# Optimization experiments

Measured on AMD Instinct MI355X. Metric: run time of the kernel, lower is better.

## Reference

```python
import math
import jax, jax.numpy as jnp
from jax import lax

D_MODEL = 1024
BATCH = 4
SEQ = 8192
DEPTH = 2

PLE_DIM = 256
N_EVEN = (DEPTH + 1) // 2
N_ODD = DEPTH // 2

DA_HEADS = 4
DA_HEAD_DIM = 64
DA_V_DIM = 2 * DA_HEAD_DIM
DA_QK_WIDTH = DA_HEADS * 2 * DA_HEAD_DIM
DA_WIDTH = DA_HEADS * DA_V_DIM

HG_HEADS = 4
HG_KDIM = 128
HG_VDIM = 128
HG_KWIDTH = HG_HEADS * HG_KDIM
HG_WIDTH = HG_HEADS * HG_VDIM
HG_CHUNK = 64

DL_HEADS = 16
DL_HEAD_DIM = D_MODEL // DL_HEADS
DL_PAIRS = ((128, 1), (512, 4), (2048, 16))

FFN_DIM = 4 * D_MODEL
ROPE_THETA = 500000.0
ROT_DIM = 64 // 4
ALPHA = (2 * DEPTH) ** 0.25
BETA = (8 * DEPTH) ** -0.25
LN_EPS = 1e-5
Q_BLOCK = 128


def layer_norm(x, g, b):
    xf = x.astype(jnp.float32)
    mu = jnp.mean(xf, -1, keepdims=True)
    var = jnp.mean(jnp.square(xf - mu), -1, keepdims=True)
    return ((xf - mu) * lax.rsqrt(var + LN_EPS) * g + b).astype(x.dtype)


def rms_norm(x, g):
    xf = x.astype(jnp.float32)
    return (xf * lax.rsqrt(jnp.mean(xf * xf, -1, keepdims=True) + LN_EPS) * g).astype(x.dtype)


def rope_tables(seq):
    inv = ROPE_THETA ** (-jnp.arange(0, ROT_DIM, 2, dtype=jnp.float32) / ROT_DIM)
    ang = jnp.arange(seq, dtype=jnp.float32)[:, None] * inv[None, :]
    return jnp.cos(ang), jnp.sin(ang)


def partial_rope(x, cos, sin):
    half = ROT_DIM // 2
    x1, x2, xp = x[..., :half], x[..., half:ROT_DIM], x[..., ROT_DIM:]
    c, s = cos.astype(x.dtype), sin.astype(x.dtype)
    return jnp.concatenate([x1 * c - x2 * s, x1 * s + x2 * c, xp], axis=-1)


def diff_attention(qa, ka, va, lam_params, sub_g, lam_init, cos, sin):
    B, S = qa.shape[:2]
    q = partial_rope(qa.transpose(0, 2, 3, 1, 4), cos, sin) * (DA_HEAD_DIM ** -0.5)
    k = partial_rope(ka.transpose(0, 2, 3, 1, 4), cos, sin)
    v = va.transpose(0, 2, 1, 3)
    lp = lam_params.astype(jnp.float32)
    lam = jnp.exp(jnp.sum(lp[0] * lp[1])) - jnp.exp(jnp.sum(lp[2] * lp[3])) + lam_init
    nb = S // Q_BLOCK
    qb = q.reshape(B, DA_HEADS, 2, nb, Q_BLOCK, DA_HEAD_DIM).transpose(3, 0, 1, 2, 4, 5)
    kpos = jnp.arange(S)

    def block(args):
        qi, i = args
        s = jnp.einsum('bhcqd,bhckd->bhcqk', qi, k).astype(jnp.float32)
        qpos = i * Q_BLOCK + jnp.arange(Q_BLOCK)
        s = jnp.where(kpos[None, :] <= qpos[:, None], s, -jnp.inf)
        pr = jax.nn.softmax(s, axis=-1)
        a = pr[:, :, 0] - lam * pr[:, :, 1]
        return jnp.einsum('bhqk,bhkd->bhqd', a.astype(v.dtype), v)

    o = lax.map(block, (qb, jnp.arange(nb)))
    o = o.transpose(1, 2, 0, 3, 4).reshape(B, DA_HEADS, S, DA_V_DIM)
    o = rms_norm(o, sub_g) * (1.0 - lam_init)
    return o.transpose(0, 2, 1, 3).reshape(B, S, DA_WIDTH)


def hgrn2(hq, hf, hi, hg, lb, out_g):
    B, S, H, dk = hq.shape
    dv = hi.shape[-1]
    f32 = jnp.float32
    q = jax.nn.silu(hq.astype(f32))
    f = lb + (1.0 - lb) * jax.nn.sigmoid(hf.astype(f32))
    kk = 1.0 - f
    logf = jnp.log(f)
    C = HG_CHUNK
    n = S // C

    def chunks(t):
        return t.reshape(B, n, C, H, t.shape[-1]).transpose(1, 0, 3, 2, 4)

    qc, kc, lc, vc = chunks(q), chunks(kk), chunks(logf), chunks(hi.astype(f32))
    b = jnp.cumsum(lc, axis=-2)
    b_last = b[..., C - 1:C, :]
    b_mid = b[..., C // 2 - 1:C // 2, :]
    a = jnp.einsum('nbhtk,nbhsk->nbhts', qc * jnp.exp(b - b_mid), kc * jnp.exp(b_mid - b))
    a = jnp.where(jnp.tril(jnp.ones((C, C), bool)), a, 0.0)
    o_intra = jnp.einsum('nbhts,nbhsv->nbhtv', a, vc)
    q_out = qc * jnp.exp(b)
    k_st = kc * jnp.exp(b_last - b)
    decay = jnp.exp(b_last[..., 0, :])

    def step(state, xs):
        qo, ks, vv, dc = xs
        o_inter = jnp.einsum('bhtk,bhkv->bhtv', qo, state)
        state = dc[..., None] * state + jnp.einsum('bhsk,bhsv->bhkv', ks, vv)
        return state, o_inter

    s0 = jnp.zeros((B, H, dk, dv), f32)
    _, o_inter = lax.scan(step, s0, (q_out, k_st, vc, decay))
    o = (o_intra + o_inter).transpose(1, 0, 3, 2, 4).reshape(B, S, H, dv)
    o = rms_norm(o, out_g) * jax.nn.silu(hg.astype(f32))
    return o.reshape(B, S, H * dv).astype(hi.dtype)


def even_mixer(x, w_in, w_out, lam_params, sub_g, lb, hg_g, lam_init, cos, sin):
    B, S, _ = x.shape
    h = x @ w_in
    sizes = (DA_QK_WIDTH, DA_QK_WIDTH, DA_WIDTH, HG_KWIDTH, HG_KWIDTH, HG_WIDTH, HG_WIDTH)
    cuts = [sum(sizes[:i + 1]) for i in range(len(sizes) - 1)]
    qa, ka, va, hq, hf, hi, hg = jnp.split(h, cuts, axis=-1)
    o_a = diff_attention(qa.reshape(B, S, DA_HEADS, 2, DA_HEAD_DIM),
                         ka.reshape(B, S, DA_HEADS, 2, DA_HEAD_DIM),
                         va.reshape(B, S, DA_HEADS, DA_V_DIM),
                         lam_params, sub_g, lam_init, cos, sin)
    o_b = hgrn2(hq.reshape(B, S, HG_HEADS, HG_KDIM), hf.reshape(B, S, HG_HEADS, HG_KDIM),
                hi.reshape(B, S, HG_HEADS, HG_VDIM), hg.reshape(B, S, HG_HEADS, HG_VDIM),
                lb.reshape(HG_HEADS, HG_KDIM), hg_g)
    return jnp.concatenate([o_a.astype(x.dtype), o_b.astype(x.dtype)], axis=-1) @ w_out


def dilated_branch(q, k, v, dil, span):
    B, H, S, hd = q.shape
    L = S // dil

    def to_res(t):
        return t.reshape(B, H, L, dil, hd).transpose(0, 1, 3, 2, 4)

    blk = span
    nb = -(-L // blk)
    pad = nb * blk - L

    def padl(t, front):
        return jnp.pad(t, ((0, 0), (0, 0), (0, 0), (front, pad), (0, 0)))

    qp = padl(to_res(q), 0).reshape(B, H, dil, nb, blk, hd)
    kp = padl(to_res(k), blk).reshape(B, H, dil, nb + 1, blk, hd)
    vp = padl(to_res(v), blk).reshape(B, H, dil, nb + 1, blk, hd)
    kw = jnp.concatenate([kp[:, :, :, :-1], kp[:, :, :, 1:]], axis=-2)
    vw = jnp.concatenate([vp[:, :, :, :-1], vp[:, :, :, 1:]], axis=-2)
    s = jnp.einsum('bhrnqd,bhrnkd->bhrnqk', qp, kw).astype(jnp.float32)
    a_idx = jnp.arange(blk)[:, None]
    c_idx = jnp.arange(2 * blk)[None, :]
    dist = blk + a_idx - c_idx
    key_idx = (jnp.arange(nb)[:, None, None] - 1) * blk + c_idx[None]
    valid = (dist >= 0)[None] & (dist <= span)[None] & (key_idx >= 0)
    s = jnp.where(valid, s, -jnp.inf)
    m = jnp.max(s, axis=-1, keepdims=True)
    e = jnp.exp(s - m)
    den = jnp.sum(e, axis=-1)
    o = jnp.einsum('bhrnqk,bhrnkd->bhrnqd', e.astype(v.dtype), vw) / den[..., None].astype(v.dtype)
    lse = m[..., 0] + jnp.log(den)
    o = o.reshape(B, H, dil, nb * blk, hd)[:, :, :, :L].transpose(0, 1, 3, 2, 4).reshape(B, H, S, hd)
    lse = lse.reshape(B, H, dil, nb * blk)[..., :L].transpose(0, 1, 3, 2).reshape(B, H, S)
    return o, lse


def odd_mixer(x, w_in, w_out, cos, sin):
    B, S, D = x.shape
    q, k, v = jnp.split(x @ w_in, 3, axis=-1)

    def heads(t):
        return t.reshape(B, S, DL_HEADS, DL_HEAD_DIM).transpose(0, 2, 1, 3)

    q = partial_rope(heads(q), cos, sin) * (DL_HEAD_DIM ** -0.5)
    k = partial_rope(heads(k), cos, sin)
    v = heads(v)
    outs, lses = [], []
    for (w, d) in DL_PAIRS:
        o, lse = dilated_branch(q, k, v, d, w // d)
        outs.append(o)
        lses.append(lse)
    wts = jax.nn.softmax(jnp.stack(lses, axis=0), axis=0)
    o = jnp.einsum('gbhs,gbhsd->bhsd', wts.astype(v.dtype), jnp.stack(outs, axis=0))
    return o.transpose(0, 2, 1, 3).reshape(B, S, D) @ w_out


def setup_inputs(seed: int = 0) -> dict:
    key = jax.random.key(seed)
    ks = jax.random.split(key, 20)
    f32 = jnp.float32

    def nrm(k, shape, s):
        return jax.random.normal(k, shape, f32) * s

    def gain(k, shape):
        return 1.0 + 0.02 * jax.random.normal(k, shape, f32)

    even_in = 2 * DA_QK_WIDTH + DA_WIDTH + 2 * HG_KWIDTH + 2 * HG_WIDTH
    return {
        "x": nrm(ks[0], (BATCH, SEQ, D_MODEL), 1.0),
        "p": nrm(ks[1], (DEPTH, BATCH, SEQ, PLE_DIM), 1.0),
        "ev_w_in": nrm(ks[2], (N_EVEN, D_MODEL, even_in), D_MODEL ** -0.5),
        "ev_w_out": nrm(ks[3], (N_EVEN, DA_WIDTH + HG_WIDTH, D_MODEL), BETA * (DA_WIDTH + HG_WIDTH) ** -0.5),
        "da_lambda": nrm(ks[4], (N_EVEN, 4, DA_HEAD_DIM), 0.1),
        "da_subln_g": gain(ks[5], (N_EVEN, DA_V_DIM)),
        "hg_lb_logits": nrm(ks[6], (N_EVEN + 1, HG_KWIDTH), 0.1),
        "hg_norm_g": gain(ks[7], (N_EVEN, HG_VDIM)),
        "od_w_in": nrm(ks[8], (N_ODD, D_MODEL, 3 * D_MODEL), D_MODEL ** -0.5),
        "od_w_out": nrm(ks[9], (N_ODD, D_MODEL, D_MODEL), BETA * D_MODEL ** -0.5),
        "ln1_g": gain(ks[10], (DEPTH, D_MODEL)),
        "ln1_b": nrm(ks[11], (DEPTH, D_MODEL), 0.02),
        "ffn_w1": nrm(ks[12], (DEPTH, D_MODEL, FFN_DIM), D_MODEL ** -0.5),
        "ffn_w2": nrm(ks[13], (DEPTH, FFN_DIM, D_MODEL), BETA * FFN_DIM ** -0.5),
        "ln2_g": gain(ks[14], (DEPTH, D_MODEL)),
        "ln2_b": nrm(ks[15], (DEPTH, D_MODEL), 0.02),
        "ple_w_proj": nrm(ks[16], (DEPTH, PLE_DIM, D_MODEL), PLE_DIM ** -0.5),
        "ple_w_gate": nrm(ks[17], (DEPTH, D_MODEL, D_MODEL), D_MODEL ** -0.5),
        "ple_norm_g": gain(ks[18], (DEPTH, D_MODEL)),
    }


def reference(x, p, ev_w_in, ev_w_out, da_lambda, da_subln_g, hg_lb_logits, hg_norm_g,
              od_w_in, od_w_out, ln1_g, ln1_b, ffn_w1, ffn_w2, ln2_g, ln2_b,
              ple_w_proj, ple_w_gate, ple_norm_g):
    S = x.shape[1]
    cos, sin = rope_tables(S)
    lb_all = jnp.cumsum(jax.nn.softmax(hg_lb_logits.astype(jnp.float32), axis=0), axis=0)
    for l in range(DEPTH):
        j = l // 2
        if l % 2 == 0:
            lam_init = 0.8 - 0.6 * math.exp(-0.3 * l)
            mix = even_mixer(x, ev_w_in[j], ev_w_out[j], da_lambda[j], da_subln_g[j],
                             lb_all[j], hg_norm_g[j], lam_init, cos, sin)
        else:
            mix = odd_mixer(x, od_w_in[j], od_w_out[j], cos, sin)
        x = layer_norm(ALPHA * x + mix, ln1_g[l], ln1_b[l])
        hdn = jnp.square(jax.nn.relu(x @ ffn_w1[l]))
        x = layer_norm(ALPHA * x + hdn @ ffn_w2[l], ln2_g[l], ln2_b[l])
        e = rms_norm(p[l] @ ple_w_proj[l], ple_norm_g[l])
        x = x + jax.nn.sigmoid(x @ ple_w_gate[l]) * e
    return x
```

## Files before the change

kernel.hip:

```cpp
#include <hip/hip_runtime.h>
#include <hip/hip_cooperative_groups.h>
#include <cstdio>
#include <cstdint>
namespace cg = cooperative_groups;
namespace pg8 {
#define PG8_LAS __attribute__((address_space(3)))
typedef unsigned short bf16_t;
typedef short bf16x8 __attribute__((ext_vector_type(8)));
typedef float f32x4 __attribute__((ext_vector_type(4)));
typedef unsigned u32x4 __attribute__((ext_vector_type(4)));
constexpr int BM = 256, BK = 64, HALF = 128, HTB = HALF * BK * 2  , STAGE_BYTES = 8 * HTB, NXCD = 8, WGM = 8;

__host__ __device__ __forceinline__ int lds_byte(int r, int c) { const int st = (r >> 4) * 2 + (c >> 5), rr = r & 15, cc = c & 31, ob = rr * 64 + cc * 2; return st * 1024 + (ob ^ (((ob >> 9) & 1) << 5)); }
__host__ __device__ __forceinline__ void stage_rc(int b, int& R, int& C) { const int st = b / 1024, sb = b % 1024, swz = sb ^ (((sb >> 9) & 1) << 5); R = (st >> 1) * 16 + swz / 64; C = (st & 1) * 32 + (swz % 64) / 2; }
__host__ __device__ __forceinline__ int perm32(int rho) { const int n = rho >> 4, i = rho & 15; return 8 * (i >> 2) + 4 * n + (i & 3); }

struct Unit { int pm, pn; };
struct Gemm { const bf16_t* A; const bf16_t* Bt; int M, N, K; };

struct StaticOrder {
    int nM, nN, nwg, G, c;
    __host__ __device__ void init(int M, int N, int G_, int c_) { nM = M / BM; nN = N / BM; nwg = nM * nN; G = G_; c = c_; }
    __host__ __device__ bool next(int i, Unit& u) const {
        const long L = (long)i * G + c; if (L >= nwg) return false;
// ... 268 lines not shown
#pragma unroll
        for (int ai = 0; ai < 2; ++ai)
#pragma unroll
        for (int mp = 0; mp < 2; ++mp) {
            const int rowa = u.pm * BM + ai * HALF + wr * 64 + mp * 32 + fr;
            u32x4 yw[2][2], ew[2][2]; float mu[2], rstd[2], rs[2];
#pragma unroll
            for (int m = 0; m < 2; ++m)
#pragma unroll
                for (int bj = 0; bj < 2; ++bj) { const size_t o2 = (size_t)(rowa + m * 16) * 1024 + col0 + bj * HALF; yw[m][bj] = *(const u32x4*)(yb + o2); ew[m][bj] = *(const u32x4*)(E + o2); }
#pragma unroll
            for (int m = 0; m < 2; ++m) { const int row = rowa + m * 16; const f32x2 sv = *(const f32x2*)(st + 2 * row); rs[m] = rowss[row]; mu[m] = sv.x; rstd[m] = sv.y; }
#pragma unroll
            for (int m = 0; m < 2; ++m) { rs[m] = __builtin_amdgcn_rsqf(rs[m] * (1.0f / 1024.0f) + 1e-5f); mu[m] *= (1.f / 1024.f); rstd[m] = __builtin_amdgcn_rsqf(rstd[m] * (1.f / 1024.f) - mu[m] * mu[m] + 1e-5f); }
#pragma unroll
            for (int bj = 0; bj < 2; ++bj)
#pragma unroll
                for (int n = 0; n < 2; ++n) { const int c = col0 + bj * HALF + n * 4;
                    const f32x4 gv = *(const f32x4*)(gp + c), g2v = *(const f32x4*)(g2 + c), b2v = *(const f32x4*)(b2 + c), c1v = *(const f32x4*)(c1 + c), c2v = *(const f32x4*)(c2 + c);
#pragma unroll
                    for (int m = 0; m < 2; ++m) { const size_t o2 = (size_t)(rowa + m * 16) * 1024 + c;
                        const unsigned y0 = n ? yw[m][bj].z : yw[m][bj].x, y1 = n ? yw[m][bj].w : yw[m][bj].y, e0 = n ? ew[m][bj].z : ew[m][bj].x, e1 = n ? ew[m][bj].w : ew[m][bj].y;
                        const f32x4 yv = {__uint_as_float(y0 << 16), __uint_as_float(y0 & 0xffff0000u), __uint_as_float(y1 << 16), __uint_as_float(y1 & 0xffff0000u)};
                        const f32x4 ef = {__uint_as_float(e0 << 16), __uint_as_float(e0 & 0xffff0000u), __uint_as_float(e1 << 16), __uint_as_float(e1 & 0xffff0000u)};
                        const f32x4 xv = (yv - mu[m]) * rstd[m] * g2v + b2v;
                        const f32x4 a = (acc[ai][bj][2 * mp + m][n] - mu[m] * c1v) * rstd[m] + c2v; f32x4 o;
#pragma unroll
                        for (int e = 0; e < 4; ++e) o[e] = xv[e] + ef[e] * rs[m] * gv[e] * __builtin_amdgcn_rcpf(1.f + __expf(-a[e]));
                        if (x) *(f32x4*)(x + o2) = o;
                        if (xb) { typedef unsigned u32x2v __attribute__((ext_vector_type(2))); u32x2v w; w.x = cvt_pk_bf16(o[0], o[1]); w.y = cvt_pk_bf16(o[2], o[3]); *(u32x2v*)(xb + o2) = w; } } }
            asm volatile("" ::: "memory");
        }
    }
};
}
#define PG8_SP2 true
#define PG8_ALIGN true
#include <hip/hip_bf16.h>
#include <cmath>
namespace attn_body {
using bf16=__hip_bfloat16;
using bf16x8=__attribute__((ext_vector_type(8)))short;
using s16x4=__attribute__((ext_vector_type(4)))short;
using f32x16=__attribute__((ext_vector_type(16)))float;
using u32x4=__attribute__((ext_vector_type(4)))unsigned;
// ... 346 lines not shown
        const float mean = wave_sum(s, lane) * (1.f / 1024.f); float s2 = 0.f;
#pragma unroll
        for (int j = 0; j < 4; ++j) { v[j] = v[j] - mean; s2 += (v[j][0] * v[j][0] + v[j][1] * v[j][1]) + (v[j][2] * v[j][2] + v[j][3] * v[j][3]); }
        const float rstd = 1.f / sqrtf(wave_sum(s2, lane) * (1.f / 1024.f) + LN_EPS);
        v2u* o8 = (v2u*)(XBo + (size_t)m * 1024) + lane;
#pragma unroll
        for (int j = 0; j < 4; ++j) { const f32x4 gv = ((const f32x4*)g)[lane + 64 * j], bv = ((const f32x4*)bta)[lane + 64 * j];
            const f32x4 o = v[j] * rstd * gv + bv; xr[64 * j] = o; v2u w; w.x = pk2(o[0], o[1]); w.y = pk2(o[2], o[3]); o8[64 * j] = w; }
        if (rowss && lane == 0) rowss[m] = 0.f;
        if (prow) { const f32x4 pv = ((const f32x4*)(prow + (size_t)m * 256))[lane]; v2u w; w.x = pk2(pv[0], pv[1]); w.y = pk2(pv[2], pv[3]); ((v2u*)(PBo + (size_t)m * 256))[lane] = w; }
    }
}
__device__ __forceinline__ void p_rows(const float* prow, u16* PBo, int gw, int NGW, int lane) {
    for (int m = gw; m < MTOK; m += NGW) { const f32x4 pv = ((const f32x4*)(prow + (size_t)m * 256))[lane]; v2u w; w.x = pk2(pv[0], pv[1]); w.y = pk2(pv[2], pv[3]); ((v2u*)(PBo + (size_t)m * 256))[lane] = w; }
}
__device__ __forceinline__ void diff_combine(const u16* AUX, u16* MIX, const float* lam_p, const float* subg, int gw, int NGW, int lane) {
    const float s01 = wave_sum(lam_p[lane] * lam_p[64 + lane], lane), s23 = wave_sum(lam_p[128 + lane] * lam_p[192 + lane], lane);
    const float lam = __expf(s01) - __expf(s23) + 0.2f;
    const int h = lane >> 4, d0 = (lane & 15) * 8;
    float gv[8];
#pragma unroll
    for (int e = 0; e < 8; ++e) gv[e] = subg[d0 + e] * 0.8f;
    for (int m = gw; m < MTOK; m += NGW) {
        const v4u a0 = *(const v4u*)(AUX + (size_t)m * 1024 + h * 256 + d0), a1 = *(const v4u*)(AUX + (size_t)m * 1024 + h * 256 + 128 + d0);
        float o[8];
        o[0] = bflo(a0.x) - lam * bflo(a1.x); o[1] = bfhi(a0.x) - lam * bfhi(a1.x); o[2] = bflo(a0.y) - lam * bflo(a1.y); o[3] = bfhi(a0.y) - lam * bfhi(a1.y);
        o[4] = bflo(a0.z) - lam * bflo(a1.z); o[5] = bfhi(a0.z) - lam * bfhi(a1.z); o[6] = bflo(a0.w) - lam * bflo(a1.w); o[7] = bfhi(a0.w) - lam * bfhi(a1.w);
        float ss = 0.f;
#pragma unroll
        for (int e = 0; e < 8; ++e) ss += o[e] * o[e];
// ... 8 lines not shown
constexpr int O_QA = 0, O_KA = O_QA + 64 * P_QA, O_QO = O_KA + 64 * P_QA, O_KST = O_QO + 64 * P_QO, O_V = O_KST + 64 * P_TR, O_OST = O_V + 64 * P_TR, O_TOT = O_OST + 64 * 132 * 4, O_DEC = O_TOT + 2048, O_END = O_DEC + 512;
static_assert(O_END <= 131072, "hgrn lds");
template <bool OUT>
__device__ __forceinline__ void item(LAS unsigned char* L, const u16* __restrict__ H, int it, const float* __restrict__ lbv, float* Send, float* Drun, const float* __restrict__ outg, u16* MIX, const int tid, const float* Sst = nullptr) {
    const int  lane = tid & 63, w = __builtin_amdgcn_readfirstlane(tid >> 6), r = lane & 31, h = lane >> 5;
    const int tt = w & 1, vt = w >> 1;
    const int bh = it >> 4, run = it & 15, b = bh >> 2, hh = bh & 3;
    const int kd = tid & 127, seg = tid >> 7;
    const size_t row0 = (size_t)b * 8192 + (size_t)run * 512;
    const float lb = lbv[hh * 128 + kd];
    LAS float* TOT = (LAS float*)(L + O_TOT); LAS float* DEC = (LAS float*)(L + O_DEC); LAS float* OST = (LAS float*)(L + O_OST);
    f32x16 S[4];
#pragma unroll
    for (int k = 0; k < 4; ++k) S[k] = f32x16{};
    if (OUT && run > 0) {
#pragma unroll
        for (int k = 0; k < 4; ++k)
#pragma unroll
            for (int i = 0; i < 16; ++i) S[k][i] = Sst[((((size_t)it * 4 + vt) * 4 + k) * 16 + i) * 64 + lane];
    }
    float bsum = 0.f;
    u16 nf[16], nq[16]; v4u nv[2];
#define HG_ISSUE(rowc_) do { _Pragma("unroll") for (int i = 0; i < 16; ++i) { const u16* p = H + ((rowc_) + seg * 16 + i) * NIN0 + hh * 128 + kd; nf[i] = p[2048]; if (OUT) nq[i] = p[1536]; } \
        _Pragma("unroll") for (int n = 0; n < 2; ++n) { const int id = tid + 512 * n, t = id >> 4, c = id & 15; nv[n] = *(const v4u*)(H + ((rowc_) + t) * NIN0 + 2560 + hh * 128 + c * 8); } } while (0)
    HG_ISSUE(row0);
    for (int ch = 0; ch < 8; ++ch) {
        const size_t rowc = row0 + ch * 64;
        float fg[16], cs[16], hq[16];
#pragma unroll
        for (int i = 0; i < 16; ++i) { fg[i] = bf2f(nf[i]); if (OUT) hq[i] = bf2f(nq[i]); }
#pragma unroll
        for (int n = 0; n < 2; ++n) { const int id = tid + 512 * n, t = id >> 4, c = id & 15; *(LAS v4u*)(L + O_V + t * P_TR + c * 16) = nv[n]; }
        if (ch + 1 < 8) HG_ISSUE(rowc + 64);
        float runs = 0.f;
#pragma unroll
        for (int i = 0; i < 16; ++i) { const float sg = __builtin_amdgcn_rcpf(1.f + __expf(-fg[i])); const float f = lb + (1.f - lb) * sg; fg[i] = (1.f - lb) * (1.f - sg); runs += __logf(f); cs[i] = runs; }
        TOT[seg * 128 + kd] = runs;
        __syncthreads();
        const float t0 = TOT[kd], t1 = TOT[128 + kd], t2 = TOT[256 + kd], t3 = TOT[384 + kd];
        const float off = (seg > 0 ? t0 : 0.f) + (seg > 1 ? t1 : 0.f) + (seg > 2 ? t2 : 0.f);
        const float bmid = t0 + t1, blast = (t0 + t1) + (t2 + t3);
        const float elm = __expf(blast - bmid), em = __expf(bmid);
#pragma unroll
        for (int i = 0; i < 16; ++i) {
            const int t = seg * 16 + i; const float bi = off + cs[i];
            const float e1 = __expf(bi - bmid), e2 = __builtin_amdgcn_rcpf(e1); const float kk = fg[i];
            *(LAS u16*)(L + O_KST + t * P_TR + kd * 2) = (u16)f2bf(kk * e2 * elm);
            if (OUT) { const float q = hq[i] * __builtin_amdgcn_rcpf(1.f + __expf(-hq[i]));
                *(LAS u16*)(L + O_QA + t * P_QA + kd * 2) = (u16)f2bf(q * e1);
                *(LAS u16*)(L + O_KA + t * P_QA + kd * 2) = (u16)f2bf(kk * e2);
                *(LAS u16*)(L + O_QO + t * P_QO + kd * 2) = (u16)f2bf(q * e1 * em); }
        }
        if (seg == 0) { DEC[kd] = __expf(blast); bsum += blast; }
        __syncthreads();
        if (OUT) {
            f32x16 acc = f32x16{};
            for (int st = 0; st <= tt; ++st) {
                f32x16 X = f32x16{};
#pragma unroll
                for (int ks = 0; ks < 8; ++ks) { const bf16x8 a = *(LAS bf16x8*)(L + O_KA + (32 * st + r) * P_QA + (16 * ks + 8 * h) * 2); const bf16x8 bq = *(LAS bf16x8*)(L + O_QA + (32 * tt + r) * P_QA + (16 * ks + 8 * h) * 2); X = MFMA32(a, bq, X); }
                if (st == tt) {
#pragma unroll
                    for (int i = 0; i < 16; ++i) if (crow(i, h) > r) X[i] = 0.f; }
#pragma unroll
                for (int s2 = 0; s2 < 2; ++s2) { const bf16x8 pa = pack8(X, 8 * s2); const bf16x8 vf = trfrag(L + O_V, P_TR, 32 * st + 16 * s2 + 4 * h, 8, 32 * vt, lane); acc = MFMA32(pa, vf, acc); }
            }
// ... 10 lines not shown
        }
#pragma unroll
        for (int k = 0; k < 4; ++k) {
#pragma unroll
            for (int i = 0; i < 16; ++i) S[k][i] *= DEC[32 * k + crow(i, h)];
#pragma unroll
            for (int ks = 0; ks < 4; ++ks) { const bf16x8 a = trfrag(L + O_KST, P_TR, 16 * ks + 8 * h, 4, 32 * k, lane); const bf16x8 bv = trfrag(L + O_V, P_TR, 16 * ks + 8 * h, 4, 32 * vt, lane); S[k] = MFMA32(a, bv, S[k]); }
        }
        __syncthreads();
        if (OUT) {
            const int t = tid >> 3, c8 = tid & 7; float o[16]; float ss = 0.f;
#pragma unroll
            for (int j = 0; j < 4; ++j) { const f32x4 v = *(LAS f32x4*)(OST + t * 132 + c8 * 16 + 4 * j); o[4 * j] = v[0]; o[4 * j + 1] = v[1]; o[4 * j + 2] = v[2]; o[4 * j + 3] = v[3]; ss += (v[0] * v[0] + v[1] * v[1]) + (v[2] * v[2] + v[3] * v[3]); }
            ss += shx(ss, 1, lane); ss += shx(ss, 2, lane); ss += shx(ss, 4, lane);
            const float rs = __builtin_amdgcn_rsqf(ss * (1.f / 128.f) + LN_EPS);
            const u16* gp = H + (rowc + t) * NIN0 + 3072 + hh * 128 + c8 * 16; u16* op = MIX + (rowc + t) * 1024 + 512 + hh * 128 + c8 * 16;
#pragma unroll
            for (int j = 0; j < 2; ++j) { const v4u gvv = *(const v4u*)(gp + 8 * j); const unsigned gw_[4] = {gvv.x, gvv.y, gvv.z, gvv.w}; unsigned ow[4];
#pragma unroll
                for (int e = 0; e < 4; ++e) { const float g0 = bflo(gw_[e]), g1 = bfhi(gw_[e]); const int c = 8 * j + 2 * e;
                    const float y0 = o[c] * rs * outg[c8 * 16 + c] * (g0 * __builtin_amdgcn_rcpf(1.f + __expf(-g0))), y1 = o[c + 1] * rs * outg[c8 * 16 + c + 1] * (g1 * __builtin_amdgcn_rcpf(1.f + __expf(-g1)));
                    ow[e] = pk2(y0, y1); }
                *(v4u*)(op + 8 * j) = (v4u){ow[0], ow[1], ow[2], ow[3]}; }
        }
    }
    if (!OUT) {
        if (tt == 0) {
#pragma unroll
            for (int k = 0; k < 4; ++k)
#pragma unroll
                for (int i = 0; i < 16; ++i) Send[((((size_t)it * 4 + vt) * 4 + k) * 16 + i) * 64 + lane] = S[k][i]; }
        if (seg == 0) Drun[it * 128 + kd] = __expf(bsum);
    }
// ... 93 lines not shown
    issue(QKV, DL_TASK(0), tid, pk, pv, qn);
    for (int kr = 0; kr < nround; ++kr) {
        const int task = DL_TASK(kr);
        const Dec d = decode(task);
#pragma unroll
        for (int n = 0; n < 6; ++n) { const int id = tid + 512 * n, c = id >> 3, ch = id & 7; *(LAS v4u*)(L + O_K + c * KP + ch * 16) = pk[n]; *(LAS v4u*)(L + O_V + c * VP + ch * 16) = pv[n]; }
        bf16x8 qf[4];
#pragma unroll
        for (int ks = 0; ks < 4; ++ks) qf[ks] = qn[ks];
        __syncthreads();
        if (kr + 1 < nround) issue(QKV, DL_TASK(kr + 1), tid, pk, pv, qn);
        const int i0 = d.i0, g = d.g, sh = d.sh;
        const int qpos = d.res + ((i0 + 32 * w + r) << sh);
        f32x16 X[5];
#pragma unroll
        for (int kb = 0; kb < 5; ++kb) {
            X[kb] = f32x16{};
#pragma unroll
            for (int ks = 0; ks < 4; ++ks) { const bf16x8 kf = *(LAS bf16x8*)(L + O_K + (32 * w + 32 * kb + r) * KP + (16 * ks + 8 * h) * 2); X[kb] = MFMA32(kf, qf[ks], X[kb]); }
        }
        float m = -INFINITY;
#pragma unroll
        for (int kb = 0; kb < 5; ++kb)
#pragma unroll
            for (int i = 0; i < 16; ++i) { const int c = crow(i, h); bool valid = (i0 - 128 + 32 * w + 32 * kb + c) >= 0;
                if (kb == 0) valid = valid && (c >= r);
                if (kb == 4) valid = valid && (c <= r);
                X[kb][i] = valid ? X[kb][i] : -INFINITY; m = fmaxf(m, X[kb][i]); }
        m = fmaxf(m, shx(m, 32, lane));
        float l = 0.f;
#pragma unroll
        for (int kb = 0; kb < 5; ++kb)
#pragma unroll
            for (int i = 0; i < 16; ++i) { X[kb][i] = __builtin_amdgcn_exp2f(X[kb][i] - m); l += X[kb][i]; }
        l += shx(l, 32, lane);
        f32x16 y[2]; y[0] = f32x16{}; y[1] = f32x16{};
#pragma unroll
        for (int kb = 0; kb < 5; ++kb)
#pragma unroll
            for (int s2 = 0; s2 < 2; ++s2) { const bf16x8 pb = pack8(X[kb], 8 * s2);
#pragma unroll
                for (int dt = 0; dt < 2; ++dt) { const bf16x8 a = trfrag(L + O_V, VP, 32 * w + 32 * kb + 16 * s2 + 4 * h, 8, 32 * dt, lane); y[dt] = MFMA32(a, pb, y[dt]); } }
        const float inv = 1.f / l;
        u16* ob = (g == 0 ? OBg0 : g == 1 ? OBg1 : OBg2) + (d.rowb + qpos) * 1024 + d.hd * 64;
#pragma unroll
        for (int dt = 0; dt < 2; ++dt)
#pragma unroll
            for (int gq = 0; gq < 4; ++gq) { v2u wv; wv.x = pk2(y[dt][4 * gq] * inv, y[dt][4 * gq + 1] * inv); wv.y = pk2(y[dt][4 * gq + 2] * inv, y[dt][4 * gq + 3] * inv); *(v2u*)(ob + 32 * dt + 8 * gq + 4 * h) = wv; }
        if (h == 0) LSE[((size_t)g * MTOK + d.rowb + qpos) * 16 + d.hd] = (m + __log2f(l)) * 0.6931471805599453f;
        __syncthreads();
    }
}
}
__device__ __forceinline__ void dil_merge(const u16* OB0, const u16* OB1, const u16* OB2, const float* LSE, u16* MIX, int gw, int NGW, int lane) {
    const int hd = lane >> 2, dq = (lane & 3) * 16;
    for (int m = gw; m < MTOK; m += NGW) {
        const float l0 = LSE[((size_t)m) * 16 + hd], l1 = LSE[((size_t)MTOK + m) * 16 + hd], l2 = LSE[((size_t)2 * MTOK + m) * 16 + hd];
        const float mx = fmaxf(l0, fmaxf(l1, l2)); float w0 = __expf(l0 - mx), w1 = __expf(l1 - mx), w2 = __expf(l2 - mx); const float iz = 1.f / (w0 + w1 + w2); w0 *= iz; w1 *= iz; w2 *= iz;
        const size_t off = (size_t)m * 1024 + hd * 64 + dq;
#pragma unroll
        for (int j = 0; j < 2; ++j) { const v4u a = *(const v4u*)(OB0 + off + 8 * j), bq = *(const v4u*)(OB1 + off + 8 * j), c = *(const v4u*)(OB2 + off + 8 * j);
            const unsigned aw[4] = {a.x, a.y, a.z, a.w}, bw[4] = {bq.x, bq.y, bq.z, bq.w}, cw[4] = {c.x, c.y, c.z, c.w}; unsigned ow[4];
#pragma unroll
// ... 97 lines not shown
    grid.sync();
    { unsigned cnt = 0, mine = 0;
#pragma unroll
      for (unsigned jx = 0; jx < 16; ++jx) { const unsigned c = bar_ld(&barw[64 * jx]); cnt += (c > 0u) ? 1u : 0u; mine = (jx == myx) ? c : mine; }
      nloc = (unsigned)__builtin_amdgcn_readfirstlane((int)mine); nxc = (unsigned)__builtin_amdgcn_readfirstlane((int)cnt); }

    for (int l = 0; l < 2; ++l) {
        const u16* Ain = (l == 0) ? XB : (const u16*)X;
        if (l == 0) {
            for (int rep_ = 0; rep_ < REP_P1; ++rep_) { { pg8::EpiStore E{HB, NIN0, 0, 1024, 512, cs, nullptr, nullptr, nullptr}; run_gemm(lds, Ain, (const u16*)(ws + WS_WIN0), NIN0, 1024, E, tid0); } }
            GSYNC();
#ifndef NO_HGA
            for (int rep_ = 0; rep_ < REP_HGA; ++rep_) { for (int it = vcu; it < 256; it += G) { PHASE_IDS(); hg::item<false>(lds, HB, it, lbv, HGS, HGD, nullptr, nullptr, tid); } }
#endif
            GSYNC();
            { PHASE_IDS(); hg::scan(HGS, HGD, (float*)X, bx * 512 + tid, NGW * 64); }
            __syncthreads();
            for (int rep_ = 0; rep_ < REP_ATT; ++rep_)
            for (int i = 0; i < 2048; ++i) {
                int tidA = tid0; asm volatile("" : "+v"(tidA));
                int pair, qb;
                if (G == 256) { if (i >= 8) break; const int s = vcu & 3, k = 7 - i; pair = vcu >> 2; qb = 4 * k + ((k & 1) ? 3 - s : s); }
                else { const int u = vcu + i * G; if (u >= 2048) break; pair = u >> 5; qb = 31 - (u & 31); }
                const int b = pair >> 4, vh = pair & 15, hh = vh >> 2, c = (vh >> 1) & 1, half = vh & 1;
#ifndef NO_ATTN
                attn_body::attn_unit<8>(b, (2 * hh + c) * 64, 512 + (2 * hh + c) * 64, 1024 + hh * 128 + half * 64, vh * 64, qb,
                                        (const attn_body::bf16*)HB, (const attn_body::bf16*)HB, (const attn_body::bf16*)HB, (attn_body::bf16*)AUX, (char*)lds_raw, tidA);
#endif
            }
            GSYNC();
#ifndef NO_HGC
            for (int rep_ = 0; rep_ < REP_HGC; ++rep_) { for (int it = vcu; it < 256; it += G) { PHASE_IDS(); hg::item<true>(lds, HB, it, lbv, HGS, HGD, A.hg_norm_g, MIX, tid, (const float*)X); } }
#endif
            for (int rep_ = 0; rep_ < REP_CMB; ++rep_) { { PHASE_IDS(); diff_combine(AUX, MIX, A.da_lambda, A.da_subln_g, gw, NGW, lane); } }
            GSYNC();
        } else {
            { pg8::EpiStore E{HB, NIN1, 0, 2048, 1024, cs, nullptr, nullptr, nullptr}; run_gemm(lds, Ain, (const u16*)(ws + WS_WIN1), NIN1, 1024, E, tid0); }
            GSYNC();
#ifndef NO_DIL
            for (int rep_ = 0; rep_ < REP_DIL; ++rep_) { { PHASE_IDS(); dl::phase(lds, HB, AUX, OB1, XB, LSE, vcu, G, tid); } }
#endif
            GSYNC();
            for (int rep_ = 0; rep_ < REP_MRG; ++rep_) { { PHASE_IDS(); dil_merge(AUX, OB1, XB, LSE, MIX, gw, NGW, lane); } }
            GSYNC();
        }
        float* rowss = rowss0 + (size_t)l * MTOK; float* st1 = stats0 + (size_t)(2 * l) * MTOK * 2; float* st2 = stats0 + (size_t)(2 * l + 1) * MTOK * 2; const float* cv = cvec0 + l * 10240;
        { PHASE_IDS(); p_rows(A.p + (size_t)l * MTOK * PLE, AUX, gw, NGW, lane); }
        { pg8::EpiResid E{Ain, XB, nullptr, nullptr, nullptr, st1}; run_gemm<HEAVY_ALIGN>(lds, MIX, (const u16*)(ws + (l == 0 ? WS_WOUT0 : WS_WOUT1)), 1024, 1024, E, tid0); }
#ifdef PROBE_OUTP
        { pg8::EpiStore E{HB + (size_t)64 * MiB, 1024, 0, 0, 0, cs, nullptr, nullptr, nullptr}; run_gemm(lds, MIX, (const u16*)(ws + WS_WOUT0), 1024, 1024, E, tid0); }
#endif
#ifdef PROBE_RESID
        { pg8::EpiResid E{XB, HB + (size_t)64 * MiB, st1, A.ln1_g, A.ln1_b, PROBE_RESID == 2 ? (float*)nullptr : (float*)(HB + (size_t)96 * MiB)}; run_gemm(lds, MIX, (const u16*)(ws + WS_WOUT0), 1024, 1024, E, tid0); }
#endif
        GSYNC();
        for (int rep_ = 0; rep_ < REP_P6; ++rep_) { pg8::EpiStore E{HB, FFD, 1, 0, 0, cs, st1, cv, cv + 4096}; run_gemm(lds, XB, (const u16*)(ws + WS_W1 + l * 8 * MiB), FFD, 1024, E, tid0); }
        { pg8::EpiE E{MIX, rowss}; run_gemm(lds, AUX, (const u16*)(ws + WS_WP + l * (MiB / 2)), 1024, PLE, E, tid0); }
        GSYNC();
#ifdef PROBE_EGEMM
        for (int q_ = 0; q_ < PROBE_EGEMM; ++q_) { pg8::EpiE E{AUX, (float*)(ws + WS_LSE)}; run_gemm(lds, AUX, (const u16*)(ws + WS_WP + l * (MiB / 2)), 1024, PLE, E, tid0); }
#endif
#ifdef PROBE_FFN2
        { pg8::EpiStore E{AUX, 1024, 0, 0, 0, cs, nullptr, nullptr, nullptr}; run_gemm(lds, HB, (const u16*)(ws + WS_W2 + l * 8 * MiB), 1024, FFD, E, tid0); }
#endif
        { pg8::EpiResid E{XB, XB, st1, A.ln1_g + l * 1024, A.ln1_b + l * 1024, st2}; run_gemm<HEAVY_ALIGN>(lds, HB, (const u16*)(ws + WS_W2 + l * 8 * MiB), 1024, FFD, E, tid0); }
// ... 31 lines not shown
```

Before: 3.083 ms.

## Fuse diff-attn combine per block, drop HGRN scan phase, vectorize epilogues

Several changes land together. The separate HGRN scan phase and one grid sync are removed; the HGRN output items now run right after the accumulate phase, presumably reading chunk-state prefixes directly through a new Sst==nullptr path. Differential attention is regrouped so each work item runs all four sub-heads of a q-block and then does the lambda combine plus sub-RMSNorm in-block, which removes the global diff_combine pass. Smaller edits batch LDS K-fragment loads ahead of the MFMAs in the dilated branch, hoist its masking, use permlane32_swap for 16-byte output stores, widen the gate epilogue stores, and prefetch the HGRN gate values. The cost is more per-block serialisation and a different load balance across CUs.

```diff
diff --git a/kernel.hip b/kernel.hip
--- a/kernel.hip
+++ b/kernel.hip
@@ -306,21 +306,23 @@
 #pragma unroll
             for (int m = 0; m < 2; ++m) { rs[m] = __builtin_amdgcn_rsqf(rs[m] * (1.0f / 1024.0f) + 1e-5f); mu[m] *= (1.f / 1024.f); rstd[m] = __builtin_amdgcn_rsqf(rstd[m] * (1.f / 1024.f) - mu[m] * mu[m] + 1e-5f); }
 #pragma unroll
-            for (int bj = 0; bj < 2; ++bj)
-#pragma unroll
-                for (int n = 0; n < 2; ++n) { const int c = col0 + bj * HALF + n * 4;
-                    const f32x4 gv = *(const f32x4*)(gp + c), g2v = *(const f32x4*)(g2 + c), b2v = *(const f32x4*)(b2 + c), c1v = *(const f32x4*)(c1 + c), c2v = *(const f32x4*)(c2 + c);
-#pragma unroll
-                    for (int m = 0; m < 2; ++m) { const size_t o2 = (size_t)(rowa + m * 16) * 1024 + c;
+            for (int bj = 0; bj < 2; ++bj) { const int c = col0 + bj * HALF;
+                f32x4 gv[2], g2v[2], b2v[2], c1v[2], c2v[2];
+#pragma unroll
+                for (int n = 0; n < 2; ++n) { gv[n] = *(const f32x4*)(gp + c + 4 * n); g2v[n] = *(const f32x4*)(g2 + c + 4 * n); b2v[n] = *(const f32x4*)(b2 + c + 4 * n); c1v[n] = *(const f32x4*)(c1 + c + 4 * n); c2v[n] = *(const f32x4*)(c2 + c + 4 * n); }
+#pragma unroll
+                for (int m = 0; m < 2; ++m) { const size_t o2 = (size_t)(rowa + m * 16) * 1024 + c; f32x4 o[2];
+#pragma unroll
+                    for (int n = 0; n < 2; ++n) {
                         const unsigned y0 = n ? yw[m][bj].z : yw[m][bj].x, y1 = n ? yw[m][bj].w : yw[m][bj].y, e0 = n ? ew[m][bj].z : ew[m][bj].x, e1 = n ? ew[m][bj].w : ew[m][bj].y;
                         const f32x4 yv = {__uint_as_float(y0 << 16), __uint_as_float(y0 & 0xffff0000u), __uint_as_float(y1 << 16), __uint_as_float(y1 & 0xffff0000u)};
                         const f32x4 ef = {__uint_as_float(e0 << 16), __uint_as_float(e0 & 0xffff0000u), __uint_as_float(e1 << 16), __uint_as_float(e1 & 0xffff0000u)};
-                        const f32x4 xv = (yv - mu[m]) * rstd[m] * g2v + b2v;
-                        const f32x4 a = (acc[ai][bj][2 * mp + m][n] - mu[m] * c1v) * rstd[m] + c2v; f32x4 o;
-#pragma unroll
-                        for (int e = 0; e < 4; ++e) o[e] = xv[e] + ef[e] * rs[m] * gv[e] * __builtin_amdgcn_rcpf(1.f + __expf(-a[e]));
-                        if (x) *(f32x4*)(x + o2) = o;
-                        if (xb) { typedef unsigned u32x2v __attribute__((ext_vector_type(2))); u32x2v w; w.x = cvt_pk_bf16(o[0], o[1]); w.y = cvt_pk_bf16(o[2], o[3]); *(u32x2v*)(xb + o2) = w; } } }
+                        const f32x4 xv = (yv - mu[m]) * rstd[m] * g2v[n] + b2v[n];
+                        const f32x4 a = (acc[ai][bj][2 * mp + m][n] - mu[m] * c1v[n]) * rstd[m] + c2v[n];
+#pragma unroll
+                        for (int e = 0; e < 4; ++e) o[n][e] = xv[e] + ef[e] * rs[m] * gv[n][e] * __builtin_amdgcn_rcpf(1.f + __expf(-a[e])); }
+                    if (x) { *(f32x4*)(x + o2) = o[0]; *(f32x4*)(x + o2 + 4) = o[1]; }
+                    if (xb) { u32x4 w; w.x = cvt_pk_bf16(o[0][0], o[0][1]); w.y = cvt_pk_bf16(o[0][2], o[0][3]); w.z = cvt_pk_bf16(o[1][0], o[1][1]); w.w = cvt_pk_bf16(o[1][2], o[1][3]); *(u32x4*)(xb + o2) = w; } } }
             asm volatile("" ::: "memory");
         }
     }
@@ -697,6 +699,30 @@
 __device__ __forceinline__ void p_rows(const float* prow, u16* PBo, int gw, int NGW, int lane) {
     for (int m = gw; m < MTOK; m += NGW) { const f32x4 pv = ((const f32x4*)(prow + (size_t)m * 256))[lane]; v2u w; w.x = pk2(pv[0], pv[1]); w.y = pk2(pv[2], pv[3]); ((v2u*)(PBo + (size_t)m * 256))[lane] = w; }
 }
+__device__ __forceinline__ void diff_combine_block(const u16* AUX, u16* MIX, const float* lam_p, const float* subg, size_t row0, int h, int tid) {
+    const int lane = tid & 63;
+    const float s01 = wave_sum(lam_p[lane] * lam_p[64 + lane], lane), s23 = wave_sum(lam_p[128 + lane] * lam_p[192 + lane], lane);
+    const float lam = __expf(s01) - __expf(s23) + 0.2f;
+    const int d0 = (tid & 15) * 8;
+    float gv[8];
+#pragma unroll
+    for (int e = 0; e < 8; ++e) gv[e] = subg[d0 + e] * 0.8f;
+#pragma unroll
+    for (int it = 0; it < 8; ++it) {
+        const size_t m = row0 + (tid >> 4) + 32 * it;
+        const v4u a0 = *(const v4u*)(AUX + m * 1024 + h * 256 + d0), a1 = *(const v4u*)(AUX + m * 1024 + h * 256 + 128 + d0);
+        float o[8];
+        o[0] = bflo(a0.x) - lam * bflo(a1.x); o[1] = bfhi(a0.x) - lam * bfhi(a1.x); o[2] = bflo(a0.y) - lam * bflo(a1.y); o[3] = bfhi(a0.y) - lam * bfhi(a1.y);
+        o[4] = bflo(a0.z) - lam * bflo(a1.z); o[5] = bfhi(a0.z) - lam * bfhi(a1.z); o[6] = bflo(a0.w) - lam * bflo(a1.w); o[7] = bfhi(a0.w) - lam * bfhi(a1.w);
+        float ss = 0.f;
+#pragma unroll
+        for (int e = 0; e < 8; ++e) ss += o[e] * o[e];
+        ss += shx(ss, 1, lane); ss += shx(ss, 2, lane); ss += shx(ss, 4, lane); ss += shx(ss, 8, lane);
+        const float rs = __builtin_amdgcn_rsqf(ss * (1.f / 128.f) + LN_EPS);
+        v4u w; w.x = pk2(o[0] * rs * gv[0], o[1] * rs * gv[1]); w.y = pk2(o[2] * rs * gv[2], o[3] * rs * gv[3]); w.z = pk2(o[4] * rs * gv[4], o[5] * rs * gv[5]); w.w = pk2(o[6] * rs * gv[6], o[7] * rs * gv[7]);
+        *(v4u*)(MIX + m * 1024 + h * 128 + d0) = w;
+    }
+}
 __device__ __forceinline__ void diff_combine(const u16* AUX, u16* MIX, const float* lam_p, const float* subg, int gw, int NGW, int lane) {
     const float s01 = wave_sum(lam_p[lane] * lam_p[64 + lane], lane), s23 = wave_sum(lam_p[128 + lane] * lam_p[192 + lane], lane);
     const float lam = __expf(s01) - __expf(s23) + 0.2f;
@@ -735,15 +761,25 @@
 #pragma unroll
     for (int k = 0; k < 4; ++k) S[k] = f32x16{};
     if (OUT && run > 0) {
-#pragma unroll
-        for (int k = 0; k < 4; ++k)
-#pragma unroll
-            for (int i = 0; i < 16; ++i) S[k][i] = Sst[((((size_t)it * 4 + vt) * 4 + k) * 16 + i) * 64 + lane];
+        if (Sst) {
+#pragma unroll
+            for (int k = 0; k < 4; ++k)
+#pragma unroll
+                for (int i = 0; i < 16; ++i) S[k][i] = Sst[((((size_t)it * 4 + vt) * 4 + k) * 16 + i) * 64 + lane];
+        } else {
+            for (int rp = 0; rp < run; ++rp) { const int ip = bh * 16 + rp;
+#pragma unroll
+                for (int k = 0; k < 4; ++k)
+#pragma unroll
+                    for (int i = 0; i < 16; ++i) S[k][i] = Drun[ip * 128 + 32 * k + crow(i, h)] * S[k][i] + Send[((((size_t)ip * 4 + vt) * 4 + k) * 16 + i) * 64 + lane];
+            }
+        }
     }
     float bsum = 0.f;
-    u16 nf[16], nq[16]; v4u nv[2];
+    u16 nf[16], nq[16]; v4u nv[2]; v4u ng[2] = {{0u, 0u, 0u, 0u}, {0u, 0u, 0u, 0u}};
 #define HG_ISSUE(rowc_) do { _Pragma("unroll") for (int i = 0; i < 16; ++i) { const u16* p = H + ((rowc_) + seg * 16 + i) * NIN0 + hh * 128 + kd; nf[i] = p[2048]; if (OUT) nq[i] = p[1536]; } \
-        _Pragma("unroll") for (int n = 0; n < 2; ++n) { const int id = tid + 512 * n, t = id >> 4, c = id & 15; nv[n] = *(const v4u*)(H + ((rowc_) + t) * NIN0 + 2560 + hh * 128 + c * 8); } } while (0)
+        _Pragma("unroll") for (int n = 0; n < 2; ++n) { const int id = tid + 512 * n, t = id >> 4, c = id & 15; nv[n] = *(const v4u*)(H + ((rowc_) + t) * NIN0 + 2560 + hh * 128 + c * 8); } \
+        if (OUT) { const u16* gp_ = H + ((rowc_) + (tid >> 3)) * NIN0 + 3072 + hh * 128 + (tid & 7) * 16; ng[0] = *(const v4u*)gp_; ng[1] = *(const v4u*)(gp_ + 8); } } while (0)
     HG_ISSUE(row0);
     for (int ch = 0; ch < 8; ++ch) {
         const size_t rowc = row0 + ch * 64;
@@ -752,6 +788,7 @@
         for (int i = 0; i < 16; ++i) { fg[i] = bf2f(nf[i]); if (OUT) hq[i] = bf2f(nq[i]); }
 #pragma unroll
         for (int n = 0; n < 2; ++n) { const int id = tid + 512 * n, t = id >> 4, c = id & 15; *(LAS v4u*)(L + O_V + t * P_TR + c * 16) = nv[n]; }
+        const v4u gc0 = ng[0], gc1 = ng[1];
         if (ch + 1 < 8) HG_ISSUE(rowc + 64);
         float runs = 0.f;
 #pragma unroll
@@ -763,14 +800,18 @@
         const float bmid = t0 + t1, blast = (t0 + t1) + (t2 + t3);
         const float elm = __expf(blast - bmid), em = __expf(bmid);
 #pragma unroll
-        for (int i = 0; i < 16; ++i) {
-            const int t = seg * 16 + i; const float bi = off + cs[i];
-            const float e1 = __expf(bi - bmid), e2 = __builtin_amdgcn_rcpf(e1); const float kk = fg[i];
-            *(LAS u16*)(L + O_KST + t * P_TR + kd * 2) = (u16)f2bf(kk * e2 * elm);
-            if (OUT) { const float q = hq[i] * __builtin_amdgcn_rcpf(1.f + __expf(-hq[i]));
-                *(LAS u16*)(L + O_QA + t * P_QA + kd * 2) = (u16)f2bf(q * e1);
-                *(LAS u16*)(L + O_KA + t * P_QA + kd * 2) = (u16)f2bf(kk * e2);
-                *(LAS u16*)(L + O_QO + t * P_QO + kd * 2) = (u16)f2bf(q * e1 * em); }
+        for (int i = 0; i < 16; i += 2) {
+            const int t = seg * 16 + i; float kst[2], qa[2], ka[2], qo[2];
+#pragma unroll
+            for (int u = 0; u < 2; ++u) { const float bi = off + cs[i + u];
+                const float e1 = __expf(bi - bmid), e2 = __builtin_amdgcn_rcpf(e1); const float kk = fg[i + u];
+                ka[u] = kk * e2; kst[u] = ka[u] * elm;
+                if (OUT) { const float q = hq[i + u] * __builtin_amdgcn_rcpf(1.f + __expf(-hq[i + u])); qa[u] = q * e1; qo[u] = qa[u] * em; } }
+            { const unsigned w = pk2(kst[0], kst[1]); *(LAS u16*)(L + O_KST + t * P_TR + kd * 2) = (u16)w; *(LAS u16*)(L + O_KST + (t + 1) * P_TR + kd * 2) = (u16)(w >> 16); }
+            if (OUT) {
+                { const unsigned w = pk2(qa[0], qa[1]); *(LAS u16*)(L + O_QA + t * P_QA + kd * 2) = (u16)w; *(LAS u16*)(L + O_QA + (t + 1) * P_QA + kd * 2) = (u16)(w >> 16); }
+                { const unsigned w = pk2(ka[0], ka[1]); *(LAS u16*)(L + O_KA + t * P_QA + kd * 2) = (u16)w; *(LAS u16*)(L + O_KA + (t + 1) * P_QA + kd * 2) = (u16)(w >> 16); }
+                { const unsigned w = pk2(qo[0], qo[1]); *(LAS u16*)(L + O_QO + t * P_QO + kd * 2) = (u16)w; *(LAS u16*)(L + O_QO + (t + 1) * P_QO + kd * 2) = (u16)(w >> 16); } }
         }
         if (seg == 0) { DEC[kd] = __expf(blast); bsum += blast; }
         __syncthreads();
@@ -811,9 +852,9 @@
             for (int j = 0; j < 4; ++j) { const f32x4 v = *(LAS f32x4*)(OST + t * 132 + c8 * 16 + 4 * j); o[4 * j] = v[0]; o[4 * j + 1] = v[1]; o[4 * j + 2] = v[2]; o[4 * j + 3] = v[3]; ss += (v[0] * v[0] + v[1] * v[1]) + (v[2] * v[2] + v[3] * v[3]); }
             ss += shx(ss, 1, lane); ss += shx(ss, 2, lane); ss += shx(ss, 4, lane);
             const float rs = __builtin_amdgcn_rsqf(ss * (1.f / 128.f) + LN_EPS);
-            const u16* gp = H + (rowc + t) * NIN0 + 3072 + hh * 128 + c8 * 16; u16* op = MIX + (rowc + t) * 1024 + 512 + hh * 128 + c8 * 16;
-#pragma unroll
-            for (int j = 0; j < 2; ++j) { const v4u gvv = *(const v4u*)(gp + 8 * j); const unsigned gw_[4] = {gvv.x, gvv.y, gvv.z, gvv.w}; unsigned ow[4];
+            u16* op = MIX + (rowc + t) * 1024 + 512 + hh * 128 + c8 * 16;
+#pragma unroll
+            for (int j = 0; j < 2; ++j) { const v4u gvv = j ? gc1 : gc0; const unsigned gw_[4] = {gvv.x, gvv.y, gvv.z, gvv.w}; unsigned ow[4];
 #pragma unroll
                 for (int e = 0; e < 4; ++e) { const float g0 = bflo(gw_[e]), g1 = bfhi(gw_[e]); const int c = 8 * j + 2 * e;
                     const float y0 = o[c] * rs * outg[c8 * 16 + c] * (g0 * __builtin_amdgcn_rcpf(1.f + __expf(-g0))), y1 = o[c + 1] * rs * outg[c8 * 16 + c + 1] * (g1 * __builtin_amdgcn_rcpf(1.f + __expf(-g1)));
@@ -937,19 +978,33 @@
         const int qpos = d.res + ((i0 + 32 * w + r) << sh);
         f32x16 X[5];
 #pragma unroll
-        for (int kb = 0; kb < 5; ++kb) {
-            X[kb] = f32x16{};
-#pragma unroll
-            for (int ks = 0; ks < 4; ++ks) { const bf16x8 kf = *(LAS bf16x8*)(L + O_K + (32 * w + 32 * kb + r) * KP + (16 * ks + 8 * h) * 2); X[kb] = MFMA32(kf, qf[ks], X[kb]); }
+        for (int kb = 0; kb < 5; ++kb) X[kb] = f32x16{};
+        {
+            LAS unsigned char* kbase = L + O_K + (32 * w + r) * KP + 8 * h * 2;
+#pragma unroll
+            for (int ks = 0; ks < 4; ++ks) {
+                bf16x8 kf[5];
+#pragma unroll
+                for (int kb = 0; kb < 5; ++kb) kf[kb] = *(LAS bf16x8*)(kbase + 32 * kb * KP + 16 * ks * 2);
+#pragma unroll
+                for (int kb = 0; kb < 5; ++kb) X[kb] = MFMA32(kf[kb], qf[ks], X[kb]);
+            }
         }
         float m = -INFINITY;
+        const int kneg = 128 - i0 - 32 * w;
+#pragma unroll
+        for (int i = 0; i < 16; ++i) { const int c = crow(i, h);
+            X[0][i] = (c >= r && c >= kneg) ? X[0][i] : -INFINITY; X[4][i] = (c <= r) ? X[4][i] : -INFINITY; }
+        if (kneg > 32) {
+#pragma unroll
+            for (int kb = 1; kb < 4; ++kb)
+#pragma unroll
+                for (int i = 0; i < 16; ++i) X[kb][i] = (32 * kb + crow(i, h) >= kneg) ? X[kb][i] : -INFINITY;
+        }
 #pragma unroll
         for (int kb = 0; kb < 5; ++kb)
 #pragma unroll
-            for (int i = 0; i < 16; ++i) { const int c = crow(i, h); bool valid = (i0 - 128 + 32 * w + 32 * kb + c) >= 0;
-                if (kb == 0) valid = valid && (c >= r);
-                if (kb == 4) valid = valid && (c <= r);
-                X[kb][i] = valid ? X[kb][i] : -INFINITY; m = fmaxf(m, X[kb][i]); }
+            for (int i = 0; i < 16; i += 2) m = fmaxf(m, fmaxf(X[kb][i], X[kb][i + 1]));
         m = fmaxf(m, shx(m, 32, lane));
         float l = 0.f;
 #pragma unroll
@@ -959,17 +1014,27 @@
         l += shx(l, 32, lane);
         f32x16 y[2]; y[0] = f32x16{}; y[1] = f32x16{};
 #pragma unroll
-        for (int kb = 0; kb < 5; ++kb)
-#pragma unroll
-            for (int s2 = 0; s2 < 2; ++s2) { const bf16x8 pb = pack8(X[kb], 8 * s2);
-#pragma unroll
-                for (int dt = 0; dt < 2; ++dt) { const bf16x8 a = trfrag(L + O_V, VP, 32 * w + 32 * kb + 16 * s2 + 4 * h, 8, 32 * dt, lane); y[dt] = MFMA32(a, pb, y[dt]); } }
-        const float inv = 1.f / l;
+        for (int kb = 0; kb < 5; ++kb) {
+            bf16x8 vf[2][2];
+#pragma unroll
+            for (int s2 = 0; s2 < 2; ++s2)
+#pragma unroll
+                for (int dt = 0; dt < 2; ++dt) vf[s2][dt] = trfrag(L + O_V, VP, 32 * w + 32 * kb + 16 * s2 + 4 * h, 8, 32 * dt, lane);
+            const bf16x8 pb0 = pack8(X[kb], 0), pb1 = pack8(X[kb], 8);
+            y[0] = MFMA32(vf[0][0], pb0, y[0]); y[1] = MFMA32(vf[0][1], pb0, y[1]); y[0] = MFMA32(vf[1][0], pb1, y[0]); y[1] = MFMA32(vf[1][1], pb1, y[1]);
+        }
+        const float inv = __builtin_amdgcn_rcpf(l);
         u16* ob = (g == 0 ? OBg0 : g == 1 ? OBg1 : OBg2) + (d.rowb + qpos) * 1024 + d.hd * 64;
 #pragma unroll
         for (int dt = 0; dt < 2; ++dt)
 #pragma unroll
-            for (int gq = 0; gq < 4; ++gq) { v2u wv; wv.x = pk2(y[dt][4 * gq] * inv, y[dt][4 * gq + 1] * inv); wv.y = pk2(y[dt][4 * gq + 2] * inv, y[dt][4 * gq + 3] * inv); *(v2u*)(ob + 32 * dt + 8 * gq + 4 * h) = wv; }
+            for (int gp = 0; gp < 2; ++gp) {
+                const int ge = 2 * gp, go = 2 * gp + 1;
+                unsigned e0 = pk2(y[dt][4 * ge] * inv, y[dt][4 * ge + 1] * inv), e1 = pk2(y[dt][4 * ge + 2] * inv, y[dt][4 * ge + 3] * inv);
+                unsigned o0 = pk2(y[dt][4 * go] * inv, y[dt][4 * go + 1] * inv), o1 = pk2(y[dt][4 * go + 2] * inv, y[dt][4 * go + 3] * inv);
+                const auto s0 = __builtin_amdgcn_permlane32_swap(e0, o0, false, false); const auto s1 = __builtin_amdgcn_permlane32_swap(e1, o1, false, false);
+                const v4u wv = {s0[0], s1[0], s0[1], s1[1]};
+                *(v4u*)(ob + 32 * dt + 8 * (2 * gp + h)) = wv; }
         if (h == 0) LSE[((size_t)g * MTOK + d.rowb + qpos) * 16 + d.hd] = (m + __log2f(l)) * 0.6931471805599453f;
         __syncthreads();
     }
@@ -1097,25 +1162,29 @@
             for (int rep_ = 0; rep_ < REP_HGA; ++rep_) { for (int it = vcu; it < 256; it += G) { PHASE_IDS(); hg::item<false>(lds, HB, it, lbv, HGS, HGD, nullptr, nullptr, tid); } }
 #endif
             GSYNC();
-            { PHASE_IDS(); hg::scan(HGS, HGD, (float*)X, bx * 512 + tid, NGW * 64); }
+#ifndef NO_HGC
+            for (int rep_ = 0; rep_ < REP_HGC; ++rep_) { for (int it = vcu; it < 256; it += G) { PHASE_IDS(); hg::item<true>(lds, HB, it, lbv, HGS, HGD, A.hg_norm_g, MIX, tid); } }
+#endif
             __syncthreads();
+            int Ga = G; asm volatile("" : "+s"(Ga));
             for (int rep_ = 0; rep_ < REP_ATT; ++rep_)
-            for (int i = 0; i < 2048; ++i) {
-                int tidA = tid0; asm volatile("" : "+v"(tidA));
-                int pair, qb;
-                if (G == 256) { if (i >= 8) break; const int s = vcu & 3, k = 7 - i; pair = vcu >> 2; qb = 4 * k + ((k & 1) ? 3 - s : s); }
-                else { const int u = vcu + i * G; if (u >= 2048) break; pair = u >> 5; qb = 31 - (u & 31); }
-                const int b = pair >> 4, vh = pair & 15, hh = vh >> 2, c = (vh >> 1) & 1, half = vh & 1;
+            for (int gi = vcu; gi < 512; gi += Ga) {
+                int bhd, qb;
+                if (Ga == 256) { bhd = vcu >> 4; const int j = vcu & 15; qb = (gi < 256) ? 31 - j : j; }
+                else { bhd = gi >> 5; qb = 31 - (gi & 31); }
+                const int b = bhd >> 2, hh = bhd & 3;
+                for (int sub = 0; sub < 4; ++sub) {
+                    int tidA = tid0; asm volatile("" : "+v"(tidA));
+                    const int c = sub >> 1, half = sub & 1, vh = hh * 4 + sub;
 #ifndef NO_ATTN
-                attn_body::attn_unit<8>(b, (2 * hh + c) * 64, 512 + (2 * hh + c) * 64, 1024 + hh * 128 + half * 64, vh * 64, qb,
-                                        (const attn_body::bf16*)HB, (const attn_body::bf16*)HB, (const attn_body::bf16*)HB, (attn_body::bf16*)AUX, (char*)lds_raw, tidA);
-#endif
+                    attn_body::attn_unit<8>(b, (2 * hh + c) * 64, 512 + (2 * hh + c) * 64, 1024 + hh * 128 + half * 64, vh * 64, qb,
+                                            (const attn_body::bf16*)HB, (const attn_body::bf16*)HB, (const attn_body::bf16*)HB, (attn_body::bf16*)AUX, (char*)lds_raw, tidA);
+#endif
+                }
+                asm volatile("s_waitcnt vmcnt(0)" ::: "memory");
+                __syncthreads();
+                { PHASE_IDS(); diff_combine_block(AUX, MIX, A.da_lambda, A.da_subln_g, (size_t)b * 8192 + (size_t)qb * 256, hh, tid); }
             }
-            GSYNC();
-#ifndef NO_HGC
-            for (int rep_ = 0; rep_ < REP_HGC; ++rep_) { for (int it = vcu; it < 256; it += G) { PHASE_IDS(); hg::item<true>(lds, HB, it, lbv, HGS, HGD, A.hg_norm_g, MIX, tid, (const float*)X); } }
-#endif
-            for (int rep_ = 0; rep_ < REP_CMB; ++rep_) { { PHASE_IDS(); diff_combine(AUX, MIX, A.da_lambda, A.da_subln_g, gw, NGW, lane); } }
             GSYNC();
         } else {
             { pg8::EpiStore E{HB, NIN1, 0, 2048, 1024, cs, nullptr, nullptr, nullptr}; run_gemm(lds, Ain, (const u16*)(ws + WS_WIN1), NIN1, 1024, E, tid0); }
@@ -1131,7 +1200,7 @@
         { PHASE_IDS(); p_rows(A.p + (size_t)l * MTOK * PLE, AUX, gw, NGW, lane); }
         { pg8::EpiResid E{Ain, XB, nullptr, nullptr, nullptr, st1}; run_gemm<HEAVY_ALIGN>(lds, MIX, (const u16*)(ws + (l == 0 ? WS_WOUT0 : WS_WOUT1)), 1024, 1024, E, tid0); }
 #ifdef PROBE_OUTP
-        { pg8::EpiStore E{HB + (size_t)64 * MiB, 1024, 0, 0, 0, cs, nullptr, nullptr, nullptr}; run_gemm(lds, MIX, (const u16*)(ws + WS_WOUT0), 1024, 1024, E, tid0); }
+        for (int q_ = 0; q_ < PROBE_OUTP; ++q_) { pg8::EpiStore E{HB + (size_t)64 * MiB, 1024, 0, 0, 0, cs, nullptr, nullptr, nullptr}; run_gemm(lds, MIX, (const u16*)(ws + WS_WOUT0), 1024, 1024, E, tid0); }
 #endif
 #ifdef PROBE_RESID
         { pg8::EpiResid E{XB, HB + (size_t)64 * MiB, st1, A.ln1_g, A.ln1_b, PROBE_RESID == 2 ? (float*)nullptr : (float*)(HB + (size_t)96 * MiB)}; run_gemm(lds, MIX, (const u16*)(ws + WS_WOUT0), 1024, 1024, E, tid0); }
```

Result: no change. 3.063 ms (-0.7%).
